# Kernel optimization log

Measured on AMD Instinct MI355X. Metric: run time of the kernel, lower is better.

## Reference

```python
import math
import jax, jax.numpy as jnp
from jax import lax

D_MODEL = 1024
BATCH = 8
SEQ = 2048
DEPTH = 1
DEC_BATCH = 32
DEC_SEQ = 32
PAST_LEN = 4096

CHUNK = 64
Q_BLOCK = 128
D_INNER = 2 * D_MODEL
SSM_HEAD_DIM = 64
SSM_HEADS = D_INNER // SSM_HEAD_DIM
SSM_GROUPS = 8
HEADS_PER_GROUP = SSM_HEADS // SSM_GROUPS
SSM_STATE = 128
CONV_WIDTH = 4
CONV_DIM = D_INNER + 2 * SSM_GROUPS * SSM_STATE
MLA_HEADS = 16
QK_NOPE = 128
QK_ROPE = 64
V_HEAD = 128
Q_RANK = 512
KV_RANK = 512
ROPE_THETA = 10000.0
ATTN_SCALE = (QK_NOPE + QK_ROPE) ** -0.5
D_FF = 4 * D_MODEL
RMS_EPS = 1e-6
LN_EPS = 1e-5
ALPHA = (2 * DEPTH) ** 0.25
BETA = (8 * DEPTH) ** -0.25
IN_SPLITS = [2 * D_MODEL,
             2 * D_MODEL + D_INNER,
             2 * D_MODEL + D_INNER + CONV_DIM,
             2 * D_MODEL + D_INNER + CONV_DIM + SSM_HEADS,
             2 * D_MODEL + D_INNER + CONV_DIM + SSM_HEADS + Q_RANK]
IN_COLS = 2 * D_MODEL + D_INNER + CONV_DIM + SSM_HEADS + Q_RANK + KV_RANK + QK_ROPE


def _rmsnorm(t):
    tf = t.astype(jnp.float32)
    return (tf * lax.rsqrt(jnp.mean(tf * tf, axis=-1, keepdims=True) + RMS_EPS)).astype(t.dtype)


def _layernorm(t, g, b):
    tf = t.astype(jnp.float32)
    mu = jnp.mean(tf, axis=-1, keepdims=True)
    var = jnp.mean(jnp.square(tf - mu), axis=-1, keepdims=True)
    return ((tf - mu) * lax.rsqrt(var + LN_EPS)).astype(t.dtype) * g + b


def _rope(t, pos):
    inv = ROPE_THETA ** (-jnp.arange(0, QK_ROPE, 2, dtype=jnp.float32) / QK_ROPE)
    ang = pos.astype(jnp.float32)[:, None] * inv[None, :]
    cos = jnp.cos(ang)[None, :, None, :].astype(t.dtype)
    sin = jnp.sin(ang)[None, :, None, :].astype(t.dtype)
    t1, t2 = jnp.split(t, 2, axis=-1)
    return jnp.concatenate([t1 * cos - t2 * sin, t1 * sin + t2 * cos], axis=-1)


def _causal_conv(xbc, conv_state, conv_w, conv_b):
    L = xbc.shape[1]
    xp = jnp.concatenate([conv_state, xbc], axis=1)
    out = conv_b + sum(xp[:, k:k + L] * conv_w[k] for k in range(CONV_WIDTH))
    return jax.nn.silu(out), xp[:, L:]


def _ssd(xh, dt, a, bm, cm, s0, chunk):
    bsz, L = xh.shape[:2]
    nc = L // chunk

    def blocks(t):
        return jnp.moveaxis(t.reshape(bsz, nc, chunk, *t.shape[2:]), 1, 0)

    causal = jnp.tril(jnp.ones((chunk, chunk), dtype=bool))[None, :, :, None, None]

    def step(s, inp):
        xc, dtc, bc, cc = inp
        dtype = xc.dtype
        acum = jnp.cumsum((dtc * a).astype(jnp.float32), axis=1)
        seg = jnp.where(causal, acum[:, :, None] - acum[:, None, :], -jnp.inf)
        xdt = xc * dtc[..., None]
        cb = jnp.einsum('bign,bjgn->bijg', cc, bc)
        y = jnp.einsum('bijg,bijgr,bjgrp->bigrp', cb, jnp.exp(seg).astype(dtype), xdt)
        y = y + jnp.einsum('bign,bgrpn->bigrp', cc, s) * jnp.exp(acum).astype(dtype)[..., None]
        w_end = jnp.exp(acum[:, -1:] - acum).astype(dtype)
        s_new = (s * jnp.exp(acum[:, -1]).astype(dtype)[..., None, None]
                 + jnp.einsum('bjgr,bjgn,bjgrp->bgrpn', w_end, bc, xdt))
        return s_new.astype(s.dtype), y

    s_fin, ys = lax.scan(step, s0, (blocks(xh), blocks(dt), blocks(bm), blocks(cm)))
    return jnp.moveaxis(ys, 0, 1).reshape(xh.shape), s_fin


def _mla_attend(q_nope, q_pe, ckv, kpe, w_uk, w_uv, q_pos, k_pos):
    q_lat = jnp.einsum('bqhd,chd->bqhc', q_nope, w_uk)
    s = (jnp.einsum('bqhc,bkc->bhqk', q_lat, ckv)
         + jnp.einsum('bqhr,bkr->bhqk', q_pe, kpe)).astype(jnp.float32) * ATTN_SCALE
    mask = (k_pos[None, :] // CHUNK) <= (q_pos[:, None] // CHUNK)
    p = jax.nn.softmax(jnp.where(mask[None, None], s, -jnp.inf), axis=-1).astype(ckv.dtype)
    o_lat = jnp.einsum('bhqk,bkc->bqhc', p, ckv)
    return jnp.einsum('bqhc,chv->bqhv', o_lat, w_uv)


def _layer(x, pos0, lp, past):
    bsz, L, _ = x.shape
    dtype = x.dtype
    proj = x @ lp['w_in']
    gate_pre, z, xbc, dt_raw, q_a, kv_a = jnp.split(proj, IN_SPLITS, axis=-1)
    g_ssm, g_mla = jnp.split(jax.nn.sigmoid(gate_pre + lp['b_gate']), 2, axis=-1)
    pos = pos0 + jnp.arange(L, dtype=jnp.int32)

    if past is None:
        conv_state = jnp.zeros((bsz, CONV_WIDTH - 1, CONV_DIM), dtype)
        s0 = jnp.zeros((bsz, SSM_GROUPS, HEADS_PER_GROUP, SSM_HEAD_DIM, SSM_STATE), dtype)
        chunk = CHUNK
    else:
        conv_state = past['conv']
        s0 = past['ssm'].reshape(bsz, SSM_GROUPS, HEADS_PER_GROUP, SSM_HEAD_DIM, SSM_STATE)
        chunk = L
    xbc, conv_new = _causal_conv(xbc, conv_state, lp['conv_w'], lp['conv_b'])
    xs, bm, cm = jnp.split(xbc, [D_INNER, D_INNER + SSM_GROUPS * SSM_STATE], axis=-1)
    xh = xs.reshape(bsz, L, SSM_GROUPS, HEADS_PER_GROUP, SSM_HEAD_DIM)
    bm = bm.reshape(bsz, L, SSM_GROUPS, SSM_STATE)
    cm = cm.reshape(bsz, L, SSM_GROUPS, SSM_STATE)
    dt = jax.nn.softplus(dt_raw + lp['dt_bias']).reshape(bsz, L, SSM_GROUPS, HEADS_PER_GROUP)
    a = -jnp.exp(lp['a_log']).reshape(SSM_GROUPS, HEADS_PER_GROUP)
    yh, s_fin = _ssd(xh, dt, a, bm, cm, s0, chunk)
    yh = yh + xh * lp['d_skip'].reshape(SSM_GROUPS, HEADS_PER_GROUP, 1)
    yg = (yh.reshape(bsz, L, D_INNER) * jax.nn.silu(z)).reshape(bsz, L, SSM_GROUPS, D_INNER // SSM_GROUPS)
    yg = _rmsnorm(yg).reshape(bsz, L, D_INNER) * lp['ssm_norm_g']
    y_ssm = yg @ lp['w_ssm_proj']

    q = ((_rmsnorm(q_a) * lp['q_norm_g']) @ lp['w_q_b']).reshape(bsz, L, MLA_HEADS, QK_NOPE + QK_ROPE)
    q_nope, q_pe = jnp.split(q, [QK_NOPE], axis=-1)
    q_pe = _rope(q_pe, pos)
    ckv, kpe = jnp.split(kv_a, [KV_RANK], axis=-1)
    ckv = _rmsnorm(ckv) * lp['kv_norm_g']
    kpe = _rope(kpe[:, :, None, :], pos)[:, :, 0, :]
    if past is None:
        def block(i):
            q0 = i * Q_BLOCK
            return _mla_attend(lax.dynamic_slice_in_dim(q_nope, q0, Q_BLOCK, axis=1),
                               lax.dynamic_slice_in_dim(q_pe, q0, Q_BLOCK, axis=1),
                               ckv, kpe, lp['w_uk'], lp['w_uv'],
                               q0 + jnp.arange(Q_BLOCK, dtype=jnp.int32), pos)
        o = lax.map(block, jnp.arange(L // Q_BLOCK, dtype=jnp.int32))
        o = jnp.moveaxis(o, 0, 1).reshape(bsz, L, MLA_HEADS * V_HEAD)
    else:
        ckv_all = jnp.concatenate([past['ckv'], ckv], axis=1)
        kpe_all = jnp.concatenate([past['kpe'], kpe], axis=1)
        k_pos = jnp.arange(ckv_all.shape[1], dtype=jnp.int32)
        o = _mla_attend(q_nope, q_pe, ckv_all, kpe_all, lp['w_uk'], lp['w_uv'], pos, k_pos)
        o = o.reshape(bsz, L, MLA_HEADS * V_HEAD)
    y_mla = o @ lp['w_mla_proj']

    mix = (g_ssm * y_ssm + g_mla * y_mla) @ lp['w_out']
    h = _layernorm(ALPHA * x + mix, lp['ln1_g'], lp['ln1_b'])
    ff = jnp.square(jax.nn.relu(h @ lp['w_up'])) @ lp['w_down']
    y = _layernorm(ALPHA * h + ff, lp['ln2_g'], lp['ln2_b'])
    s_fin = s_fin.reshape(bsz, SSM_HEADS, SSM_HEAD_DIM, SSM_STATE)
    return y, ckv, kpe, s_fin, conv_new


def setup_inputs(seed: int = 0) -> dict:
    key = jax.random.key(seed)
    ks = jax.random.split(key, 32)
    f32 = jnp.float32
    nrm = lambda k, shape, s: jax.random.normal(k, shape, f32) * s
    dt0 = jnp.exp(jax.random.uniform(ks[8], (DEPTH, SSM_HEADS), f32) * (math.log(0.1) - math.log(0.001)) + math.log(0.001))
    return {
        'x_prompt': nrm(ks[0], (BATCH, SEQ, D_MODEL), 1.0),
        'x_sample': nrm(ks[1], (DEC_BATCH, DEC_SEQ, D_MODEL), 1.0),
        'cache_ckv': nrm(ks[2], (DEPTH, DEC_BATCH, PAST_LEN, KV_RANK), 1.0),
        'cache_kpe': nrm(ks[3], (DEPTH, DEC_BATCH, PAST_LEN, QK_ROPE), 1.0),
        'state_ssm': nrm(ks[4], (DEPTH, DEC_BATCH, SSM_HEADS, SSM_HEAD_DIM, SSM_STATE), 0.5),
        'state_conv': nrm(ks[5], (DEPTH, DEC_BATCH, CONV_WIDTH - 1, CONV_DIM), 1.0),
        'w_in': nrm(ks[6], (DEPTH, D_MODEL, IN_COLS), D_MODEL ** -0.5),
        'b_gate': nrm(ks[7], (DEPTH, 2 * D_MODEL), 0.02),
        'conv_w': nrm(ks[9], (DEPTH, CONV_WIDTH, CONV_DIM), CONV_WIDTH ** -0.5),
        'conv_b': nrm(ks[10], (DEPTH, CONV_DIM), 0.02),
        'dt_bias': dt0 + jnp.log(-jnp.expm1(-dt0)),
        'a_log': jnp.log(jax.random.uniform(ks[11], (DEPTH, SSM_HEADS), f32, 1.0, 16.0)),
        'd_skip': 1.0 + nrm(ks[12], (DEPTH, SSM_HEADS), 0.02),
        'ssm_norm_g': 1.0 + nrm(ks[13], (DEPTH, D_INNER), 0.02),
        'w_ssm_proj': nrm(ks[14], (DEPTH, D_INNER, D_MODEL), BETA * D_INNER ** -0.5),
        'q_norm_g': 1.0 + nrm(ks[15], (DEPTH, Q_RANK), 0.02),
        'w_q_b': nrm(ks[16], (DEPTH, Q_RANK, MLA_HEADS * (QK_NOPE + QK_ROPE)), Q_RANK ** -0.5),
        'kv_norm_g': 1.0 + nrm(ks[17], (DEPTH, KV_RANK), 0.02),
        'w_uk': nrm(ks[18], (DEPTH, KV_RANK, MLA_HEADS, QK_NOPE), KV_RANK ** -0.5),
        'w_uv': nrm(ks[19], (DEPTH, KV_RANK, MLA_HEADS, V_HEAD), BETA * KV_RANK ** -0.5),
        'w_mla_proj': nrm(ks[20], (DEPTH, MLA_HEADS * V_HEAD, D_MODEL), BETA * (MLA_HEADS * V_HEAD) ** -0.5),
        'w_out': nrm(ks[21], (DEPTH, D_MODEL, D_MODEL), BETA * D_MODEL ** -0.5),
        'ln1_g': 1.0 + nrm(ks[22], (DEPTH, D_MODEL), 0.02),
        'ln1_b': nrm(ks[23], (DEPTH, D_MODEL), 0.02),
        'w_up': nrm(ks[24], (DEPTH, D_MODEL, D_FF), BETA * D_MODEL ** -0.5),
        'w_down': nrm(ks[25], (DEPTH, D_FF, D_MODEL), BETA * D_FF ** -0.5),
        'ln2_g': 1.0 + nrm(ks[26], (DEPTH, D_MODEL), 0.02),
        'ln2_b': nrm(ks[27], (DEPTH, D_MODEL), 0.02),
    }


def reference(x_prompt, x_sample, cache_ckv, cache_kpe, state_ssm, state_conv,
              w_in, b_gate, conv_w, conv_b, dt_bias, a_log, d_skip, ssm_norm_g, w_ssm_proj,
              q_norm_g, w_q_b, kv_norm_g, w_uk, w_uv, w_mla_proj, w_out,
              ln1_g, ln1_b, w_up, w_down, ln2_g, ln2_b):
    yp, ys = x_prompt, x_sample
    st_p, st_s = [], []
    for i in range(DEPTH):
        lp = dict(w_in=w_in[i], b_gate=b_gate[i], conv_w=conv_w[i], conv_b=conv_b[i],
                  dt_bias=dt_bias[i], a_log=a_log[i], d_skip=d_skip[i], ssm_norm_g=ssm_norm_g[i],
                  w_ssm_proj=w_ssm_proj[i], q_norm_g=q_norm_g[i], w_q_b=w_q_b[i],
                  kv_norm_g=kv_norm_g[i], w_uk=w_uk[i], w_uv=w_uv[i], w_mla_proj=w_mla_proj[i],
# ... rest of the reference not shown
```

## Files before the change

kernel.hip:

```cpp
#include <hip/hip_runtime.h>
#include <cstdio>
#include <cstdint>

#ifndef MK_PER_PHASE
#define MK_PER_PHASE 0
#endif

#ifndef DIAG_REP
#define DIAG_REP 0
#endif
#ifndef DIAG_DUP_G1
#define DIAG_DUP_G1 1
#define DIAG_DUP_G2 1
#define DIAG_DUP_SSD 1
#define DIAG_DUP_ATT 0
#define DIAG_SMODE 0
#define DIAG_PMODE 0
#endif
#define NREP(k) (((DIAG_REP >> (k)) & 1) ? 2 : 1)
#define LAS __attribute__((address_space(3)))
#define GAS __attribute__((address_space(1)))
typedef unsigned short bf16_t;
typedef short bf16x8 __attribute__((ext_vector_type(8)));
typedef float f32x4 __attribute__((ext_vector_type(4)));
// ... 13 lines not shown
constexpr size_t O_YP = 0, O_YS = 16777216, O_CKVP = 17825792, O_KPEP = 26214400, O_SSMP = 27262976, O_CONVP = 29360128,
                 O_CKVS = 29458432, O_KPES = 29982720, O_SSMS = 30048256, O_CONVS = 38436864;

constexpr size_t MiB = 1u << 20;
constexpr size_t WS_CTL = 0, CTL_ZERO_BYTES = 1 * MiB;
constexpr size_t WS_ROPE = 1 * MiB;
constexpr size_t WS_WIN = 2 * MiB, WS_WQ = 21 * MiB, WS_WUK = 24 * MiB, WS_WUV = 26 * MiB, WS_BQL = 28 * MiB, WS_WUKB = 32 * MiB,
                 WS_WQL = 35 * MiB, WS_WSSM = 43 * MiB, WS_WMLA = 47 * MiB, WS_WOUT = 51 * MiB, WS_WUP = 53 * MiB, WS_WDOWN = 61 * MiB;
constexpr size_t WS_XBC = 72 * MiB;
constexpr size_t WS_Z = 208 * MiB;
constexpr size_t WS_G = 276 * MiB;
constexpr size_t WS_SMALL = 344 * MiB;
constexpr size_t WS_KN = 344 * MiB, WS_V = 408 * MiB;
constexpr size_t WS_XB = 472 * MiB;
constexpr size_t WS_QAN = 472 * MiB, WS_CKVN = 489 * MiB;
constexpr size_t WS_Q = 506 * MiB;
constexpr size_t WS_U = 506 * MiB, WS_HB = 540 * MiB;
constexpr size_t WS_QLAT = 608 * MiB;
constexpr size_t WS_YZ = 624 * MiB;
constexpr size_t WS_O = 692 * MiB;
constexpr size_t WS_KPER = 760 * MiB, WS_DT = 763 * MiB, WS_SSQ = 766 * MiB;
constexpr size_t WS_CACHE = 769 * MiB;
constexpr int KVLEN = PAST + DEC_SEQ;
constexpr size_t WS_END = 916 * MiB;
constexpr size_t WS_A1 = WS_XBC, WS_T1 = WS_Z, WS_V2 = WS_Z, WS_HF = WS_G;

constexpr int CW_BAR = 4096;
constexpr int CW_QUEUE = 16384;

constexpr int LDS_BYTES = 147456;
constexpr int LDSCTL_OFF = LDS_BYTES - 512, MISC_OFF = LDSCTL_OFF + 320;
constexpr int NWAVES = 8, NTHREADS = 512;

#define LDS_WAIT() asm volatile("s_waitcnt lgkmcnt(0)" ::: "memory")
#define VM_WAIT() asm volatile("s_waitcnt vmcnt(0)" ::: "memory")
__device__ __forceinline__ unsigned f2bf(float f) { unsigned u = __builtin_bit_cast(unsigned, f); return (u + 0x7fffu + ((u >> 16) & 1u)) >> 16; }
__device__ __forceinline__ unsigned pk2(float lo, float hi) { return f2bf(lo) | (f2bf(hi) << 16); }
__device__ __forceinline__ float bf2f(unsigned short b) { return __builtin_bit_cast(float, (unsigned)b << 16); }
__device__ __forceinline__ float bflo(unsigned w) { return __builtin_bit_cast(float, w << 16); }
__device__ __forceinline__ float bfhi(unsigned w) { return __builtin_bit_cast(float, w & 0xffff0000u); }
__device__ __forceinline__ float wave_sum(float v) {
#pragma unroll
    for (int o = 1; o < 64; o <<= 1) v += __shfl_xor(v, o);
    return v;
}
__device__ __forceinline__ float sigmoidf_(float x) { return __builtin_amdgcn_rcpf(1.f + __builtin_amdgcn_exp2f(-1.4426950408889634f * x)); }
__device__ __forceinline__ float siluf_(float x) { return x * __builtin_amdgcn_rcpf(1.f + __builtin_amdgcn_exp2f(-1.4426950408889634f * x)); }
// ... 357 lines not shown
          const f32x4 a = k0 * rk * gk0, b = k1 * rk * gk1;
          *(u32x2*)(o + 4 * lane) = (u32x2){pk2(a.x, a.y), pk2(a.z, a.w)}; *(u32x2*)(o + 256 + 4 * lane) = (u32x2){pk2(b.x, b.y), pk2(b.z, b.w)};
          float* fo = (m < MP) ? F.out + O_CKVP + (size_t)m * 512 : F.out + O_CKVS + (size_t)(m - MP) * 512;
          *(f32x4*)(fo + 4 * lane) = a; *(f32x4*)(fo + 256 + 4 * lane) = b;
          if (m >= MP) { bf16_t* cr = (bf16_t*)(ws + WS_CACHE) + ((size_t)((m - MP) >> 5) * KVLEN + PAST + ((m - MP) & 31)) * 576;
              *(u32x2*)(cr + 4 * lane) = (u32x2){pk2(a.x, a.y), pk2(a.z, a.w)}; *(u32x2*)(cr + 256 + 4 * lane) = (u32x2){pk2(b.x, b.y), pk2(b.z, b.w)}; } }
        const int pidx = (m < MP) ? (m & 2047) : 2048 + ((m - MP) & 31);
        if (lane < 32) {
            const float t1 = srow[1024 + lane], t2 = srow[1056 + lane]; const float c = ct[pidx * 32 + lane], s = st[pidx * 32 + lane];
            const float o1 = t1 * c - t2 * s, o2 = t1 * s + t2 * c;
            float* fo = (m < MP) ? F.out + O_KPEP + (size_t)m * 64 : F.out + O_KPES + (size_t)(m - MP) * 64;
            fo[lane] = o1; fo[32 + lane] = o2;
            bf16_t* o = (bf16_t*)(ws + WS_KPER) + (size_t)m * 64; o[lane] = (bf16_t)f2bf(o1); o[32 + lane] = (bf16_t)f2bf(o2);
            if (m >= MP) { bf16_t* cr = (bf16_t*)(ws + WS_CACHE) + ((size_t)((m - MP) >> 5) * KVLEN + PAST + ((m - MP) & 31)) * 576 + 512; cr[lane] = (bf16_t)f2bf(o1); cr[32 + lane] = (bf16_t)f2bf(o2); }
        } else {
            const int hh = lane - 32; const float x = srow[1088 + hh] + dtb[hh];
            const float sp = (x > 20.f) ? x : log1pf(expf(x));
            ((float*)(ws + WS_DT))[(size_t)m * 32 + hh] = sp;
        }
    }
}


namespace ssd {
constexpr int SC = 272, SX = 144;
constexpr int L_CT = 0, L_BN = L_CT + 64 * SC, L_SB = L_BN + 64 * SC, L_XT = L_SB + 64 * SC, L_XS = L_XT + 64 * SX, L_MM = L_XS + 64 * SX, L_YO = L_MM + 64 * SX,
              L_RX = L_YO + 64 * SX, L_RB = L_RX + 67 * 128, L_RC = L_RB + 67 * 256, L_SCAL = L_RC + 67 * 256, L_END = L_SCAL + 2048;
static_assert(L_END <= LDSCTL_OFF, "ssd LDS map");
typedef short v4i16 __attribute__((ext_vector_type(4)));
__device__ __forceinline__ v4i16 tr16(LAS const unsigned char* p) { return __builtin_amdgcn_ds_read_tr16_b64_v4i16((LAS v4i16*)p); }
__device__ __forceinline__ float conv4(float b, float w0, float w1, float w2, float w3, float x0, float x1, float x2, float x3) { return b + w0 * x0 + w1 * x1 + w2 * x2 + w3 * x3; }
}
__device__ __forceinline__ void ssd_item(Frame& F, const Args& args, int item) {
    using namespace ssd;
    LAS unsigned char* lds = F.lds;
    int tid_o = F.tid; asm volatile("" : "+v"(tid_o));
    const int tid = tid_o, lane = tid & 63, w = F.wave, g = lane >> 4, c16 = lane & 15;
    const bool sample = item >= 256;
    const int bb = sample ? (item - 256) >> 5 : item >> 5, h = item & 31, grp = h >> 2;
    const int nchunks = sample ? 1 : 32, nvalid = sample ? 32 : 64;
    const int rowbase = sample ? MP + bb * 32 : bb * 2048;
    unsigned char* ws = F.ws;
    const bf16_t* xbc = (const bf16_t*)(ws + WS_XBC); const bf16_t* zbuf = (const bf16_t*)(ws + WS_Z); const float* dtbuf = (const float*)(ws + WS_DT);
    const float* conv_w = args.in[8]; const float* conv_b = args.in[9];
    const float a_h = -__expf(args.in[11][h]); const float d_h = args.in[12][h];
    const int xch = h * 64 + (tid & 63);
    const float xw0 = conv_w[xch], xw1 = conv_w[4096 + xch], xw2 = conv_w[8192 + xch], xw3 = conv_w[12288 + xch], xbias = conv_b[xch];
    const int cg8 = tid & 15; const bool isC = tid >= 256; const int bcch = (isC ? 3072 : 2048) + grp * 128 + cg8 * 8;
    float bw[4][8], bbias[8];
#pragma unroll
    for (int e = 0; e < 8; ++e) { bbias[e] = conv_b[bcch + e];
#pragma unroll
        for (int k = 0; k < 4; ++k) bw[k][e] = conv_w[k * 4096 + bcch + e]; }
    const int it = w >> 1, half = w & 1;
    f32x4 st[4];
#pragma unroll
    for (int nt = 0; nt < 4; ++nt) st[nt] = (f32x4){0.f, 0.f, 0.f, 0.f};
    if (sample) {
        const float* s0 = args.in[4] + ((size_t)(bb * 32 + h) * 64) * 128;
#pragma unroll
        for (int nt = 0; nt < 4; ++nt)
#pragma unroll
            for (int r = 0; r < 4; ++r) st[nt][r] = s0[(size_t)(16 * it + 4 * g + r) * 128 + 16 * (4 * half + nt) + c16];
    }
    __syncthreads();
#pragma unroll
    for (int nt = 0; nt < 4; ++nt)
#pragma unroll
        for (int r = 0; r < 4; ++r) *(LAS bf16_t*)(lds + L_SB + (16 * it + 4 * g + r) * SC + (16 * (4 * half + nt) + c16) * 2) = (bf16_t)f2bf(st[nt][r]);

    u32x4 px, pb[2], pc[2], ph; float pdt; unsigned short pz[2][4];
    const int prow = tid >> 3, ppx = tid & 7;
    const int brow = tid >> 4, bpc = tid & 15;
    auto prefetch = [&](int c) {
        const int t0 = c * 64; const size_t r0 = (size_t)(rowbase + t0);
        const u32x4 zero4 = (u32x4){0u, 0u, 0u, 0u};
        px = (prow < nvalid) ? *(const u32x4*)(xbc + (r0 + prow) * 4096 + h * 64 + ppx * 8) : zero4;
#pragma unroll
        for (int q = 0; q < 2; ++q) { const int rr = brow + 32 * q;
            pb[q] = (rr < nvalid) ? *(const u32x4*)(xbc + (r0 + rr) * 4096 + 2048 + grp * 128 + bpc * 8) : zero4;
            pc[q] = (rr < nvalid) ? *(const u32x4*)(xbc + (r0 + rr) * 4096 + 3072 + grp * 128 + bpc * 8) : zero4; }
        ph = zero4;
        if (tid < 120) { const int hr = tid / 40, pp = tid % 40;
            const int col = (pp < 8) ? h * 64 + pp * 8 : (pp < 24) ? 2048 + grp * 128 + (pp - 8) * 8 : 3072 + grp * 128 + (pp - 24) * 8;
            if (sample) { const float* sc = args.in[5] + ((size_t)bb * 3 + hr) * 4096 + col; const f32x4 a = *(const f32x4*)sc, b2 = *(const f32x4*)(sc + 4);
                ph = (u32x4){pk2(a.x, a.y), pk2(a.z, a.w), pk2(b2.x, b2.y), pk2(b2.z, b2.w)}; }
            else if (c > 0) ph = *(const u32x4*)(xbc + (r0 - 3 + hr) * 4096 + col); }
        pdt = 0.f; if (tid < nvalid) pdt = dtbuf[(r0 + tid) * 32 + h];
#pragma unroll
        for (int pt = 0; pt < 2; ++pt)
#pragma unroll
            for (int r = 0; r < 4; ++r) { const int i = 16 * it + 4 * g + r; pz[pt][r] = (i < nvalid) ? zbuf[(r0 + i) * 2048 + h * 64 + 16 * (2 * half + pt) + c16] : (unsigned short)0; }
    };
    prefetch(0);
    for (int c = 0; c < nchunks; ++c) {
        const size_t r0 = (size_t)(rowbase + c * 64);
        *(LAS u32x4*)(lds + L_RX + (3 + prow) * 128 + ppx * 16) = px;
#pragma unroll
        for (int q = 0; q < 2; ++q) { *(LAS u32x4*)(lds + L_RB + (3 + brow + 32 * q) * 256 + bpc * 16) = pb[q]; *(LAS u32x4*)(lds + L_RC + (3 + brow + 32 * q) * 256 + bpc * 16) = pc[q]; }
        if (tid < 120) { const int hr = tid / 40, pp = tid % 40;
            if (pp < 8) *(LAS u32x4*)(lds + L_RX + hr * 128 + pp * 16) = ph;
            else if (pp < 24) *(LAS u32x4*)(lds + L_RB + hr * 256 + (pp - 8) * 16) = ph;
            else *(LAS u32x4*)(lds + L_RC + hr * 256 + (pp - 24) * 16) = ph; }
        unsigned short zc[2][4];
#pragma unroll
        for (int pt = 0; pt < 2; ++pt)
#pragma unroll
            for (int r = 0; r < 4; ++r) zc[pt][r] = pz[pt][r];
        if (w == 0) {
            const float dtj = pdt; float x = dtj * a_h;
#pragma unroll
            for (int o = 1; o < 64; o <<= 1) { const float t = __shfl_up(x, o); if (lane >= o) x += t; }
            const float tot = __shfl(x, 63);
            LAS float* sc = (LAS float*)(lds + L_SCAL);
            sc[lane] = dtj; sc[64 + lane] = x; sc[128 + lane] = dtj * __expf(tot - x); if (lane == 0) sc[192] = __expf(tot);
        }
        if (c + 1 < nchunks) prefetch(c + 1);
        __syncthreads();
        {
            LAS const float* sc = (LAS const float*)(lds + L_SCAL);
            {
                const int jg = tid >> 6, p = tid & 63; float xr[11];
#pragma unroll
                for (int q = 0; q < 11; ++q) xr[q] = bf2f(*(LAS const bf16_t*)(lds + L_RX + (8 * jg + q) * 128 + p * 2));
                float o[8], os[8];
#pragma unroll
                for (int q = 0; q < 8; ++q) { const float v = siluf_(conv4(xbias, xw0, xw1, xw2, xw3, xr[q], xr[q + 1], xr[q + 2], xr[q + 3])); o[q] = v; os[q] = v * sc[128 + 8 * jg + q]; }
                *(LAS u32x4*)(lds + L_XT + p * SX + jg * 16) = (u32x4){pk2(o[0], o[1]), pk2(o[2], o[3]), pk2(o[4], o[5]), pk2(o[6], o[7])};
                *(LAS u32x4*)(lds + L_XS + p * SX + jg * 16) = (u32x4){pk2(os[0], os[1]), pk2(os[2], os[3]), pk2(os[4], os[5]), pk2(os[6], os[7])};
            }
            {
                LAS const unsigned char* rsrc = lds + (isC ? L_RC : L_RB); LAS unsigned char* rdst = lds + (isC ? L_CT : L_BN);
#pragma unroll 1
                for (int q = 0; q < 4; ++q) {
                    const int tok = ((tid >> 4) & 15) + 16 * q;
                    u32x4 rb[4];
#pragma unroll
                    for (int k = 0; k < 4; ++k) rb[k] = *(LAS const u32x4*)(rsrc + (tok + k) * 256 + cg8 * 16);
                    float ob[8];
#pragma unroll
                    for (int e = 0; e < 8; ++e) {
                        float xb[4];
#pragma unroll
                        for (int k = 0; k < 4; ++k) { const unsigned wb = rb[k][e >> 1]; xb[k] = (e & 1) ? bfhi(wb) : bflo(wb); }
                        ob[e] = siluf_(conv4(bbias[e], bw[0][e], bw[1][e], bw[2][e], bw[3][e], xb[0], xb[1], xb[2], xb[3]));
                    }
                    *(LAS u32x4*)(rdst + tok * SC + cg8 * 16) = (u32x4){pk2(ob[0], ob[1]), pk2(ob[2], ob[3]), pk2(ob[4], ob[5]), pk2(ob[6], ob[7])};
                }
            }
        }
        __syncthreads();
        f32x4 acc1[2], acc3[2];
        {
            bf16x8 ca[4];
#pragma unroll
            for (int ks = 0; ks < 4; ++ks) ca[ks] = *(LAS const bf16x8*)(lds + L_CT + (16 * it + c16) * SC + (32 * ks + 8 * g) * 2);
#pragma unroll
            for (int t2 = 0; t2 < 2; ++t2) { const int jt = 2 * half + t2; f32x4 a1 = (f32x4){0.f, 0.f, 0.f, 0.f}, a3 = (f32x4){0.f, 0.f, 0.f, 0.f};
#pragma unroll
                for (int ks = 0; ks < 4; ++ks) {
                    const bf16x8 bfr = *(LAS const bf16x8*)(lds + L_BN + (16 * jt + c16) * SC + (32 * ks + 8 * g) * 2);
                    const bf16x8 sfr = *(LAS const bf16x8*)(lds + L_SB + (16 * jt + c16) * SC + (32 * ks + 8 * g) * 2);
                    a1 = __builtin_amdgcn_mfma_f32_16x16x32_bf16(ca[ks], bfr, a1, 0, 0, 0);
                    a3 = __builtin_amdgcn_mfma_f32_16x16x32_bf16(ca[ks], sfr, a3, 0, 0, 0);
                }
                acc1[t2] = a1; acc3[t2] = a3; }
        }
        LAS const float* sc = (LAS const float*)(lds + L_SCAL);
        const f32x4 acum_i = *(LAS const f32x4*)(sc + 64 + 16 * it + 4 * g);
        {
#pragma unroll
            for (int t2 = 0; t2 < 2; ++t2) { const int j = 16 * (2 * half + t2) + c16; const float acj = sc[64 + j], dtj = sc[j];
#pragma unroll
                for (int r = 0; r < 4; ++r) { const int i = 16 * it + 4 * g + r; const float v = (j <= i) ? acc1[t2][r] * __expf(acum_i[r] - acj) * dtj : 0.f;
                    *(LAS bf16_t*)(lds + L_MM + i * SX + j * 2) = (bf16_t)f2bf(v); } }
        }
        {
            const float dec = sc[192];
            bf16x8 xa[2];
#pragma unroll
            for (int ks = 0; ks < 2; ++ks) xa[ks] = *(LAS const bf16x8*)(lds + L_XS + (16 * it + c16) * SX + (32 * ks + 8 * g) * 2);
#pragma unroll
            for (int nt = 0; nt < 4; ++nt) { f32x4 a4 = st[nt] * dec; const int n0 = 16 * (4 * half + nt);
#pragma unroll
                for (int ks = 0; ks < 2; ++ks) {
                    LAS const unsigned char* tp = lds + L_BN + (32 * ks + 8 * g + (c16 >> 2)) * SC + (n0 + 4 * (c16 & 3)) * 2;
                    const v4i16 lo = tr16(tp), hi = tr16(tp + 4 * SC);
                    const bf16x8 bfr = (bf16x8){lo[0], lo[1], lo[2], lo[3], hi[0], hi[1], hi[2], hi[3]};
                    a4 = __builtin_amdgcn_mfma_f32_16x16x32_bf16(xa[ks], bfr, a4, 0, 0, 0);
                }
                st[nt] = a4; }
        }
        __syncthreads();
        {
            bf16x8 ma[2];
#pragma unroll
            for (int ks = 0; ks < 2; ++ks) ma[ks] = *(LAS const bf16x8*)(lds + L_MM + (16 * it + c16) * SX + (32 * ks + 8 * g) * 2);
            float ea[4];
#pragma unroll
            for (int r = 0; r < 4; ++r) ea[r] = __expf(acum_i[r]);
            float ss[4] = {0.f, 0.f, 0.f, 0.f};
#pragma unroll
            for (int t2 = 0; t2 < 2; ++t2) { const int p = 16 * (2 * half + t2) + c16;
                f32x4 y = (f32x4){acc3[t2][0] * ea[0], acc3[t2][1] * ea[1], acc3[t2][2] * ea[2], acc3[t2][3] * ea[3]};
#pragma unroll
                for (int ks = 0; ks < 2; ++ks) { const bf16x8 xfr = *(LAS const bf16x8*)(lds + L_XT + p * SX + (32 * ks + 8 * g) * 2);
                    y = __builtin_amdgcn_mfma_f32_16x16x32_bf16(ma[ks], xfr, y, 0, 0, 0); }
                const u32x2 xi = *(LAS const u32x2*)(lds + L_XT + p * SX + (16 * it + 4 * g) * 2);
                const float xv[4] = {bflo(xi.x), bfhi(xi.x), bflo(xi.y), bfhi(xi.y)};
#pragma unroll
                for (int r = 0; r < 4; ++r) { const float yy = (y[r] + d_h * xv[r]) * siluf_(bf2f(zc[t2][r])); ss[r] += yy * yy;
                    *(LAS bf16_t*)(lds + L_YO + (16 * it + 4 * g + r) * SX + p * 2) = (bf16_t)f2bf(yy); }
            }
#pragma unroll
            for (int r = 0; r < 4; ++r) { float v = ss[r]; v += __shfl_xor(v, 1); v += __shfl_xor(v, 2); v += __shfl_xor(v, 4); v += __shfl_xor(v, 8); ss[r] = v; }
            if (c16 == 0) *(LAS f32x4*)(lds + L_SCAL + 1024 + half * 256 + (16 * it + 4 * g) * 4) = (f32x4){ss[0], ss[1], ss[2], ss[3]};
#pragma unroll
            for (int nt = 0; nt < 4; ++nt)
#pragma unroll
                for (int r = 0; r < 4; ++r) *(LAS bf16_t*)(lds + L_SB + (16 * it + 4 * g + r) * SC + (16 * (4 * half + nt) + c16) * 2) = (bf16_t)f2bf(st[nt][r]);
        }
        __syncthreads();
        {
            const int row = tid >> 3, pc8 = tid & 7;
            if (row < nvalid) { const u32x4 v = *(LAS const u32x4*)(lds + L_YO + row * SX + pc8 * 16);
                *(u32x4*)((bf16_t*)(ws + WS_YZ) + (r0 + row) * 2048 + h * 64 + pc8 * 8) = v; }
            if (tid < nvalid) { LAS const float* pp = (LAS const float*)(lds + L_SCAL + 1024); ((float*)(ws + WS_SSQ))[(r0 + tid) * 32 + h] = pp[tid] + pp[64 + tid]; }
        }
    }
    {
        float* so = sample ? F.out + O_SSMS + ((size_t)(bb * 32 + h) * 64) * 128 : F.out + O_SSMP + ((size_t)(bb * 32 + h) * 64) * 128;
#pragma unroll
        for (int nt = 0; nt < 4; ++nt)
#pragma unroll
            for (int r = 0; r < 4; ++r) so[(size_t)(16 * it + 4 * g + r) * 128 + 16 * (4 * half + nt) + c16] = st[nt][r];
    }
    __syncthreads();
}


namespace att {
typedef float f32x16 __attribute__((ext_vector_type(16)));
typedef short v4i16 __attribute__((ext_vector_type(4)));
__device__ __forceinline__ v4i16 tr16(LAS const unsigned char* p) { return __builtin_amdgcn_ds_read_tr16_b64_v4i16((LAS v4i16*)p); }
constexpr float QSCALE = 0.07216878364870322f * 1.4426950408889634f;
constexpr int PK_STR = 400, PV_STR = 320, PK_BYTES = 64 * PK_STR, PV_BYTES = 64 * PV_STR, PBUF = PK_BYTES + PV_BYTES;
static_assert(2 * PBUF <= LDSCTL_OFF, "prompt attention LDS");
constexpr int SK_STR = 1040, SK_MAIN = 32 * SK_STR, SK_TAIL = 32 * 128, SK_BUF = SK_MAIN + SK_TAIL;
constexpr int SQ_STR = 528, SQ_WAVE = 16 * SQ_STR, SQ_OFF = 2 * SK_BUF;
static_assert(SQ_OFF + 8 * SQ_WAVE <= LDSCTL_OFF, "sample attention LDS");
__device__ __forceinline__ unsigned pkbf(float lo, float hi) { return pg8::cvt_pk_bf16(lo, hi); }
__device__ __forceinline__ void glds16(const void* gsrc, unsigned lds_dst) { unsigned keep;
    asm volatile("s_mov_b32 %0, m0\n\ts_mov_b32 m0, %2\n\ts_nop 0\n\tglobal_load_lds_dwordx4 %1, off\n\ts_mov_b32 m0, %0" : "=&s"(keep) : "v"(gsrc), "s"(lds_dst) : "memory"); }
__device__ __forceinline__ void glds16s(const void* sbase, unsigned voff, unsigned lds_dst) { unsigned keep;
    asm volatile("s_mov_b32 %0, m0\n\ts_mov_b32 m0, %2\n\ts_nop 4\n\tglobal_load_lds_dwordx4 %1, %3\n\ts_mov_b32 m0, %0" : "=&s"(keep) : "v"(voff), "s"(lds_dst), "s"(sbase) : "memory"); }
}

template <int MODE> __device__ __forceinline__ void attn_prompt_unit(Frame& F, int b, int h, int qb) {
    using namespace att;
    LAS unsigned char* lds = F.lds; unsigned char* ws = F.ws;
    int tid_o = F.tid; asm volatile("" : "+v"(tid_o));
    const int tid = tid_o, lane = tid & 63, w = F.wave, r32 = lane & 31, hi = lane >> 5, i16 = lane & 15, gi = lane >> 4;
// ... 406 lines not shown
#endif
    const int lo = args.ph_lo, hi = args.ph_hi;
#define IN(k) (lo <= (k) && (k) < hi)
#define BOTH(k) (IN(k) && IN((k) + 1))

    if (IN(0)) { for (int rep = 0; rep < NREP(0); ++rep) { p0_prologue(F, args); if (BOTH(0)) GRID_BAR(); } }
    if (IN(1)) {
        unsigned char* ws = args.ws;
        {
            pg8::SegOrder S; S.nseg = 1; S.G = F.G; S.c = (int)blockIdx.x; S.dup = 1;
            S.s[0] = pg8::Seg{(const char*)(ws + WS_XB), (const char*)(ws + WS_WIN), M / 256, NPROJ / 256, 0, (M / 256) * (NPROJ / 256), (size_t)256 * 1024 * 2, (size_t)256 * 1024 * 2};
            S.total = S.s[0].count; S.dup = DIAG_DUP_G1;
            EpiProj E{ws, args.out};
            pg8::gemm_phase<EpiProj, pg8::SegOrder>(F.lds, 1024, 1024, 1024, S, E);
        }
        {
            pg8::WqlOrder S{(const char*)(ws + WS_WUKB), (const char*)(ws + WS_BQL), F.G, (int)blockIdx.x};
            bf16_t* wq = (bf16_t*)(ws + WS_WQL); EpiStore E{wq, wq, wq, wq, 512, 512, 512, 512};
            pg8::gemm_phase<EpiStore, pg8::WqlOrder>(F.lds, 256, 2048, 256, S, E);
        }
        if (BOTH(1)) GRID_BAR();
    }
    if (IN(2)) { p1b_rows(F, args);
        if (BOTH(2)) GRID_BAR(); }
    if (IN(3)) {
        unsigned char* ws = args.ws;
        for (int item = F.vcu; item < 1280 + (DIAG_DUP_SSD == 2 ? 1280 : DIAG_DUP_SSD == 3 ? 256 : DIAG_DUP_SSD == 4 ? 1024 : 0); item += F.G) ssd_item(F, args, item < 1280 ? item : (DIAG_DUP_SSD == 4 ? item - 1024 : item - 1280));
        {
            pg8::SegOrder S; S.nseg = 4; S.G = F.G; S.c = (int)blockIdx.x; S.dup = DIAG_DUP_G2;
            const size_t pt = (size_t)256 * 512 * 2;
            S.s[0] = pg8::Seg{(const char*)(ws + WS_QAN), (const char*)(ws + WS_WQ), M / 256, 12, 0, (M / 256) * 12, pt, pt};
            S.s[1] = pg8::Seg{(const char*)(ws + WS_CKVN), (const char*)(ws + WS_WUK), MP / 256, 8, 816, 512, pt, pt};
            S.s[2] = pg8::Seg{(const char*)(ws + WS_CKVN), (const char*)(ws + WS_WUV), MP / 256, 8, 1328, 512, pt, pt};
            S.s[3] = pg8::Seg{(const char*)(ws + WS_QAN) + (size_t)MP * 512 * 2, (const char*)(ws + WS_WQL), MS / 256, 32, 1840, 128, pt, pt};
            S.total = 1968;
            EpiStore E{(bf16_t*)(ws + WS_Q), (bf16_t*)(ws + WS_KN), (bf16_t*)(ws + WS_V), (bf16_t*)(ws + WS_QLAT), 3072, 2048, 2048, 8192};
            pg8::gemm_phase<EpiStore, pg8::SegOrder>(F.lds, 512, 512, 512, S, E);
        }
        if (BOTH(3)) GRID_BAR();
    }
    if (IN(4)) for (int rep = 0; rep < NREP(4); ++rep) {
        const int NITEMS = 128 + 1024 + (rep ? 0 : M / 256);
        for (;;) {
            __syncthreads();
            if (F.tid == 0) MISC[0] = __hip_atomic_fetch_add(ctl + CW_QUEUE + 64 * rep, 1u, __ATOMIC_RELAXED, __HIP_MEMORY_SCOPE_AGENT);
            __syncthreads();
// ... 102 lines not shown
```

Measured before the change: 2.066 ms.

## Precompute causal conv+SiLU in separate phase, simplify SSD chunk prologue

Moves the depthwise causal conv and SiLU on xBC out of the per-head SSD item into a standalone grid-strided conv pass in phase 2, which writes activated x and B/C into new workspace buffers. Previously each head recomputed the B/C conv for its group, once per head in the group. The SSD item now loads the precomputed activations directly. It also computes the dt cumsum redundantly in every wave via shuffles instead of in wave 0 through LDS, which removes one barrier per chunk, and it reads transposed X fragments with ds_read_tr. The cost is an extra global write and read of the activations, plus a larger workspace.

```diff
diff --git a/kernel.hip b/kernel.hip
--- a/kernel.hip
+++ b/kernel.hip
@@ -59,7 +59,9 @@
 constexpr size_t WS_KPER = 760 * MiB, WS_DT = 763 * MiB, WS_SSQ = 766 * MiB;
 constexpr size_t WS_CACHE = 769 * MiB;
 constexpr int KVLEN = PAST + DEC_SEQ;
-constexpr size_t WS_END = 916 * MiB;
+constexpr size_t WS_XACT = 692 * MiB;
+constexpr size_t WS_BCACT = 916 * MiB;
+constexpr size_t WS_END = 984 * MiB;
 constexpr size_t WS_A1 = WS_XBC, WS_T1 = WS_Z, WS_V2 = WS_Z, WS_HF = WS_G;
 
 constexpr int CW_BAR = 4096;
@@ -463,14 +465,51 @@
 }
 
 
+__device__ __forceinline__ void conv_item(Frame& F, const Args& args, int item) {
+    int tid_o = F.tid; asm volatile("" : "+v"(tid_o));
+    const int tid = tid_o, rb = item >> 3, sl = item & 7, ch = sl * 512 + (tid & 63) * 8, r0 = rb * 64 + (tid >> 6) * 8;
+    unsigned char* ws = F.ws; const bf16_t* xbc = (const bf16_t*)(ws + WS_XBC);
+    const float* conv_w = args.in[8]; const float* conv_b = args.in[9];
+    float wv[4][8], bv[8];
+#pragma unroll
+    for (int k = 0; k < 4; ++k) { const f32x4 a = *(const f32x4*)(conv_w + k * 4096 + ch), c = *(const f32x4*)(conv_w + k * 4096 + ch + 4);
+        wv[k][0] = a[0]; wv[k][1] = a[1]; wv[k][2] = a[2]; wv[k][3] = a[3]; wv[k][4] = c[0]; wv[k][5] = c[1]; wv[k][6] = c[2]; wv[k][7] = c[3]; }
+    { const f32x4 a = *(const f32x4*)(conv_b + ch), c = *(const f32x4*)(conv_b + ch + 4); bv[0] = a[0]; bv[1] = a[1]; bv[2] = a[2]; bv[3] = a[3]; bv[4] = c[0]; bv[5] = c[1]; bv[6] = c[2]; bv[7] = c[3]; }
+    float h0[8], h1[8], h2[8];
+    const bool prompt = r0 < MP; const int t0 = prompt ? (r0 & 2047) : ((r0 - MP) & 31);
+    u32x4 hv[3];
+    if (t0 == 0) {
+        if (prompt) { hv[0] = hv[1] = hv[2] = (u32x4){0u, 0u, 0u, 0u}; }
+        else { const float* sc = args.in[5] + (size_t)((r0 - MP) >> 5) * 3 * 4096 + ch;
+#pragma unroll
+            for (int k = 0; k < 3; ++k) { const f32x4 a = *(const f32x4*)(sc + k * 4096), c = *(const f32x4*)(sc + k * 4096 + 4); hv[k] = (u32x4){pk2(a.x, a.y), pk2(a.z, a.w), pk2(c.x, c.y), pk2(c.z, c.w)}; } }
+    } else {
+#pragma unroll
+        for (int k = 0; k < 3; ++k) hv[k] = *(const u32x4*)(xbc + (size_t)(r0 - 3 + k) * 4096 + ch);
+    }
+#pragma unroll
+    for (int e = 0; e < 4; ++e) { h0[2 * e] = bflo(hv[0][e]); h0[2 * e + 1] = bfhi(hv[0][e]); h1[2 * e] = bflo(hv[1][e]); h1[2 * e + 1] = bfhi(hv[1][e]); h2[2 * e] = bflo(hv[2][e]); h2[2 * e + 1] = bfhi(hv[2][e]); }
+    u32x4 rv[8];
+#pragma unroll
+    for (int i = 0; i < 8; ++i) rv[i] = *(const u32x4*)(xbc + (size_t)(r0 + i) * 4096 + ch);
+    bf16_t* dst = (ch < 2048) ? (bf16_t*)(ws + WS_XACT) + (size_t)r0 * 2048 + ch : (bf16_t*)(ws + WS_BCACT) + (size_t)r0 * 2048 + (ch - 2048);
+#pragma unroll
+    for (int i = 0; i < 8; ++i) {
+        float x[8], o[8];
+#pragma unroll
+        for (int e = 0; e < 4; ++e) { x[2 * e] = bflo(rv[i][e]); x[2 * e + 1] = bfhi(rv[i][e]); }
+#pragma unroll
+        for (int e = 0; e < 8; ++e) { o[e] = siluf_(bv[e] + wv[0][e] * h0[e] + wv[1][e] * h1[e] + wv[2][e] * h2[e] + wv[3][e] * x[e]); h0[e] = h1[e]; h1[e] = h2[e]; h2[e] = x[e]; }
+        *(u32x4*)(dst + (size_t)i * 2048) = (u32x4){pk2(o[0], o[1]), pk2(o[2], o[3]), pk2(o[4], o[5]), pk2(o[6], o[7])};
+    }
+}
+
 namespace ssd {
 constexpr int SC = 272, SX = 144;
-constexpr int L_CT = 0, L_BN = L_CT + 64 * SC, L_SB = L_BN + 64 * SC, L_XT = L_SB + 64 * SC, L_XS = L_XT + 64 * SX, L_MM = L_XS + 64 * SX, L_YO = L_MM + 64 * SX,
-              L_RX = L_YO + 64 * SX, L_RB = L_RX + 67 * 128, L_RC = L_RB + 67 * 256, L_SCAL = L_RC + 67 * 256, L_END = L_SCAL + 2048;
+constexpr int L_CT = 0, L_BN = L_CT + 64 * SC, L_SB = L_BN + 64 * SC, L_XT = L_SB + 64 * SC, L_XS = L_XT + 64 * SX, L_MM = L_XS + 64 * SX, L_YO = L_MM + 64 * SX, L_SCAL = L_YO + 64 * SX, L_END = L_SCAL + 1024;
 static_assert(L_END <= LDSCTL_OFF, "ssd LDS map");
 typedef short v4i16 __attribute__((ext_vector_type(4)));
 __device__ __forceinline__ v4i16 tr16(LAS const unsigned char* p) { return __builtin_amdgcn_ds_read_tr16_b64_v4i16((LAS v4i16*)p); }
-__device__ __forceinline__ float conv4(float b, float w0, float w1, float w2, float w3, float x0, float x1, float x2, float x3) { return b + w0 * x0 + w1 * x1 + w2 * x2 + w3 * x3; }
 }
 __device__ __forceinline__ void ssd_item(Frame& F, const Args& args, int item) {
     using namespace ssd;
@@ -482,17 +521,8 @@
     const int nchunks = sample ? 1 : 32, nvalid = sample ? 32 : 64;
     const int rowbase = sample ? MP + bb * 32 : bb * 2048;
     unsigned char* ws = F.ws;
-    const bf16_t* xbc = (const bf16_t*)(ws + WS_XBC); const bf16_t* zbuf = (const bf16_t*)(ws + WS_Z); const float* dtbuf = (const float*)(ws + WS_DT);
-    const float* conv_w = args.in[8]; const float* conv_b = args.in[9];
+    const bf16_t* xact = (const bf16_t*)(ws + WS_XACT); const bf16_t* bcact = (const bf16_t*)(ws + WS_BCACT); const bf16_t* zbuf = (const bf16_t*)(ws + WS_Z); const float* dtbuf = (const float*)(ws + WS_DT);
     const float a_h = -__expf(args.in[11][h]); const float d_h = args.in[12][h];
-    const int xch = h * 64 + (tid & 63);
-    const float xw0 = conv_w[xch], xw1 = conv_w[4096 + xch], xw2 = conv_w[8192 + xch], xw3 = conv_w[12288 + xch], xbias = conv_b[xch];
-    const int cg8 = tid & 15; const bool isC = tid >= 256; const int bcch = (isC ? 3072 : 2048) + grp * 128 + cg8 * 8;
-    float bw[4][8], bbias[8];
-#pragma unroll
-    for (int e = 0; e < 8; ++e) { bbias[e] = conv_b[bcch + e];
-#pragma unroll
-        for (int k = 0; k < 4; ++k) bw[k][e] = conv_w[k * 4096 + bcch + e]; }
     const int it = w >> 1, half = w & 1;
     f32x4 st[4];
 #pragma unroll
@@ -510,24 +540,17 @@
 #pragma unroll
         for (int r = 0; r < 4; ++r) *(LAS bf16_t*)(lds + L_SB + (16 * it + 4 * g + r) * SC + (16 * (4 * half + nt) + c16) * 2) = (bf16_t)f2bf(st[nt][r]);
 
-    u32x4 px, pb[2], pc[2], ph; float pdt; unsigned short pz[2][4];
-    const int prow = tid >> 3, ppx = tid & 7;
-    const int brow = tid >> 4, bpc = tid & 15;
+    u32x4 px, pb[2], pc[2]; float pdt; unsigned short pz[2][4];
+    const int prow = tid >> 3, ppx = tid & 7, brow = tid >> 4, bpc = tid & 15;
     auto prefetch = [&](int c) {
-        const int t0 = c * 64; const size_t r0 = (size_t)(rowbase + t0);
+        const size_t r0 = (size_t)(rowbase + c * 64);
         const u32x4 zero4 = (u32x4){0u, 0u, 0u, 0u};
-        px = (prow < nvalid) ? *(const u32x4*)(xbc + (r0 + prow) * 4096 + h * 64 + ppx * 8) : zero4;
+        px = (prow < nvalid) ? *(const u32x4*)(xact + (r0 + prow) * 2048 + h * 64 + ppx * 8) : zero4;
 #pragma unroll
         for (int q = 0; q < 2; ++q) { const int rr = brow + 32 * q;
-            pb[q] = (rr < nvalid) ? *(const u32x4*)(xbc + (r0 + rr) * 4096 + 2048 + grp * 128 + bpc * 8) : zero4;
-            pc[q] = (rr < nvalid) ? *(const u32x4*)(xbc + (r0 + rr) * 4096 + 3072 + grp * 128 + bpc * 8) : zero4; }
-        ph = zero4;
-        if (tid < 120) { const int hr = tid / 40, pp = tid % 40;
-            const int col = (pp < 8) ? h * 64 + pp * 8 : (pp < 24) ? 2048 + grp * 128 + (pp - 8) * 8 : 3072 + grp * 128 + (pp - 24) * 8;
-            if (sample) { const float* sc = args.in[5] + ((size_t)bb * 3 + hr) * 4096 + col; const f32x4 a = *(const f32x4*)sc, b2 = *(const f32x4*)(sc + 4);
-                ph = (u32x4){pk2(a.x, a.y), pk2(a.z, a.w), pk2(b2.x, b2.y), pk2(b2.z, b2.w)}; }
-            else if (c > 0) ph = *(const u32x4*)(xbc + (r0 - 3 + hr) * 4096 + col); }
-        pdt = 0.f; if (tid < nvalid) pdt = dtbuf[(r0 + tid) * 32 + h];
+            pb[q] = (rr < nvalid) ? *(const u32x4*)(bcact + (r0 + rr) * 2048 + grp * 128 + bpc * 8) : zero4;
+            pc[q] = (rr < nvalid) ? *(const u32x4*)(bcact + (r0 + rr) * 2048 + 1024 + grp * 128 + bpc * 8) : zero4; }
+        pdt = (lane < nvalid) ? dtbuf[(r0 + lane) * 32 + h] : 0.f;
 #pragma unroll
         for (int pt = 0; pt < 2; ++pt)
 #pragma unroll
@@ -536,60 +559,27 @@
     prefetch(0);
     for (int c = 0; c < nchunks; ++c) {
         const size_t r0 = (size_t)(rowbase + c * 64);
-        *(LAS u32x4*)(lds + L_RX + (3 + prow) * 128 + ppx * 16) = px;
-#pragma unroll
-        for (int q = 0; q < 2; ++q) { *(LAS u32x4*)(lds + L_RB + (3 + brow + 32 * q) * 256 + bpc * 16) = pb[q]; *(LAS u32x4*)(lds + L_RC + (3 + brow + 32 * q) * 256 + bpc * 16) = pc[q]; }
-        if (tid < 120) { const int hr = tid / 40, pp = tid % 40;
-            if (pp < 8) *(LAS u32x4*)(lds + L_RX + hr * 128 + pp * 16) = ph;
-            else if (pp < 24) *(LAS u32x4*)(lds + L_RB + hr * 256 + (pp - 8) * 16) = ph;
-            else *(LAS u32x4*)(lds + L_RC + hr * 256 + (pp - 24) * 16) = ph; }
+        const float dtl = pdt; float acl = dtl * a_h;
+#pragma unroll
+        for (int o = 1; o < 64; o <<= 1) { const float t = __shfl_up(acl, o); if (lane >= o) acl += t; }
+        const float tot = __shfl(acl, 63), dec = __expf(tot);
+        const float s4l = dtl * __expf(tot - acl);
+        {
+            const float s4r = __shfl(s4l, prow);
+            *(LAS u32x4*)(lds + L_XT + prow * SX + ppx * 16) = px;
+            *(LAS u32x4*)(lds + L_XS + prow * SX + ppx * 16) = (u32x4){pk2(bflo(px[0]) * s4r, bfhi(px[0]) * s4r), pk2(bflo(px[1]) * s4r, bfhi(px[1]) * s4r), pk2(bflo(px[2]) * s4r, bfhi(px[2]) * s4r), pk2(bflo(px[3]) * s4r, bfhi(px[3]) * s4r)};
+#pragma unroll
+            for (int q = 0; q < 2; ++q) { *(LAS u32x4*)(lds + L_BN + (brow + 32 * q) * SC + bpc * 16) = pb[q]; *(LAS u32x4*)(lds + L_CT + (brow + 32 * q) * SC + bpc * 16) = pc[q]; }
+        }
         unsigned short zc[2][4];
 #pragma unroll
         for (int pt = 0; pt < 2; ++pt)
 #pragma unroll
             for (int r = 0; r < 4; ++r) zc[pt][r] = pz[pt][r];
-        if (w == 0) {
-            const float dtj = pdt; float x = dtj * a_h;
-#pragma unroll
-            for (int o = 1; o < 64; o <<= 1) { const float t = __shfl_up(x, o); if (lane >= o) x += t; }
-            const float tot = __shfl(x, 63);
-            LAS float* sc = (LAS float*)(lds + L_SCAL);
-            sc[lane] = dtj; sc[64 + lane] = x; sc[128 + lane] = dtj * __expf(tot - x); if (lane == 0) sc[192] = __expf(tot);
-        }
+        float acum_i[4];
+#pragma unroll
+        for (int r = 0; r < 4; ++r) acum_i[r] = __shfl(acl, 16 * it + 4 * g + r);
         if (c + 1 < nchunks) prefetch(c + 1);
-        __syncthreads();
-        {
-            LAS const float* sc = (LAS const float*)(lds + L_SCAL);
-            {
-                const int jg = tid >> 6, p = tid & 63; float xr[11];
-#pragma unroll
-                for (int q = 0; q < 11; ++q) xr[q] = bf2f(*(LAS const bf16_t*)(lds + L_RX + (8 * jg + q) * 128 + p * 2));
-                float o[8], os[8];
-#pragma unroll
-                for (int q = 0; q < 8; ++q) { const float v = siluf_(conv4(xbias, xw0, xw1, xw2, xw3, xr[q], xr[q + 1], xr[q + 2], xr[q + 3])); o[q] = v; os[q] = v * sc[128 + 8 * jg + q]; }
-                *(LAS u32x4*)(lds + L_XT + p * SX + jg * 16) = (u32x4){pk2(o[0], o[1]), pk2(o[2], o[3]), pk2(o[4], o[5]), pk2(o[6], o[7])};
-                *(LAS u32x4*)(lds + L_XS + p * SX + jg * 16) = (u32x4){pk2(os[0], os[1]), pk2(os[2], os[3]), pk2(os[4], os[5]), pk2(os[6], os[7])};
-            }
-            {
-                LAS const unsigned char* rsrc = lds + (isC ? L_RC : L_RB); LAS unsigned char* rdst = lds + (isC ? L_CT : L_BN);
-#pragma unroll 1
-                for (int q = 0; q < 4; ++q) {
-                    const int tok = ((tid >> 4) & 15) + 16 * q;
-                    u32x4 rb[4];
-#pragma unroll
-                    for (int k = 0; k < 4; ++k) rb[k] = *(LAS const u32x4*)(rsrc + (tok + k) * 256 + cg8 * 16);
-                    float ob[8];
-#pragma unroll
-                    for (int e = 0; e < 8; ++e) {
-                        float xb[4];
-#pragma unroll
-                        for (int k = 0; k < 4; ++k) { const unsigned wb = rb[k][e >> 1]; xb[k] = (e & 1) ? bfhi(wb) : bflo(wb); }
-                        ob[e] = siluf_(conv4(bbias[e], bw[0][e], bw[1][e], bw[2][e], bw[3][e], xb[0], xb[1], xb[2], xb[3]));
-                    }
-                    *(LAS u32x4*)(rdst + tok * SC + cg8 * 16) = (u32x4){pk2(ob[0], ob[1]), pk2(ob[2], ob[3]), pk2(ob[4], ob[5]), pk2(ob[6], ob[7])};
-                }
-            }
-        }
         __syncthreads();
         f32x4 acc1[2], acc3[2];
         {
@@ -598,37 +588,32 @@
             for (int ks = 0; ks < 4; ++ks) ca[ks] = *(LAS const bf16x8*)(lds + L_CT + (16 * it + c16) * SC + (32 * ks + 8 * g) * 2);
 #pragma unroll
             for (int t2 = 0; t2 < 2; ++t2) { const int jt = 2 * half + t2; f32x4 a1 = (f32x4){0.f, 0.f, 0.f, 0.f}, a3 = (f32x4){0.f, 0.f, 0.f, 0.f};
-#pragma unroll
-                for (int ks = 0; ks < 4; ++ks) {
-                    const bf16x8 bfr = *(LAS const bf16x8*)(lds + L_BN + (16 * jt + c16) * SC + (32 * ks + 8 * g) * 2);
-                    const bf16x8 sfr = *(LAS const bf16x8*)(lds + L_SB + (16 * jt + c16) * SC + (32 * ks + 8 * g) * 2);
-                    a1 = __builtin_amdgcn_mfma_f32_16x16x32_bf16(ca[ks], bfr, a1, 0, 0, 0);
-                    a3 = __builtin_amdgcn_mfma_f32_16x16x32_bf16(ca[ks], sfr, a3, 0, 0, 0);
-                }
+                bf16x8 bfr[4], sfr[4];
+#pragma unroll
+                for (int ks = 0; ks < 4; ++ks) { bfr[ks] = *(LAS const bf16x8*)(lds + L_BN + (16 * jt + c16) * SC + (32 * ks + 8 * g) * 2); sfr[ks] = *(LAS const bf16x8*)(lds + L_SB + (16 * jt + c16) * SC + (32 * ks + 8 * g) * 2); }
+#pragma unroll
+                for (int ks = 0; ks < 4; ++ks) { a1 = __builtin_amdgcn_mfma_f32_16x16x32_bf16(ca[ks], bfr[ks], a1, 0, 0, 0); a3 = __builtin_amdgcn_mfma_f32_16x16x32_bf16(ca[ks], sfr[ks], a3, 0, 0, 0); }
                 acc1[t2] = a1; acc3[t2] = a3; }
         }
-        LAS const float* sc = (LAS const float*)(lds + L_SCAL);
-        const f32x4 acum_i = *(LAS const f32x4*)(sc + 64 + 16 * it + 4 * g);
         {
 #pragma unroll
-            for (int t2 = 0; t2 < 2; ++t2) { const int j = 16 * (2 * half + t2) + c16; const float acj = sc[64 + j], dtj = sc[j];
+            for (int t2 = 0; t2 < 2; ++t2) { const int j = 16 * (2 * half + t2) + c16; const float acj = __shfl(acl, j), dtj = __shfl(dtl, j);
 #pragma unroll
                 for (int r = 0; r < 4; ++r) { const int i = 16 * it + 4 * g + r; const float v = (j <= i) ? acc1[t2][r] * __expf(acum_i[r] - acj) * dtj : 0.f;
                     *(LAS bf16_t*)(lds + L_MM + i * SX + j * 2) = (bf16_t)f2bf(v); } }
         }
         {
-            const float dec = sc[192];
             bf16x8 xa[2];
 #pragma unroll
-            for (int ks = 0; ks < 2; ++ks) xa[ks] = *(LAS const bf16x8*)(lds + L_XS + (16 * it + c16) * SX + (32 * ks + 8 * g) * 2);
+            for (int ks = 0; ks < 2; ++ks) { LAS const unsigned char* tp = lds + L_XS + (32 * ks + 8 * g + (c16 >> 2)) * SX + (16 * it + 4 * (c16 & 3)) * 2;
+                const v4i16 lo = tr16(tp), hi = tr16(tp + 4 * SX); xa[ks] = (bf16x8){lo[0], lo[1], lo[2], lo[3], hi[0], hi[1], hi[2], hi[3]}; }
 #pragma unroll
             for (int nt = 0; nt < 4; ++nt) { f32x4 a4 = st[nt] * dec; const int n0 = 16 * (4 * half + nt);
 #pragma unroll
                 for (int ks = 0; ks < 2; ++ks) {
                     LAS const unsigned char* tp = lds + L_BN + (32 * ks + 8 * g + (c16 >> 2)) * SC + (n0 + 4 * (c16 & 3)) * 2;
                     const v4i16 lo = tr16(tp), hi = tr16(tp + 4 * SC);
-                    const bf16x8 bfr = (bf16x8){lo[0], lo[1], lo[2], lo[3], hi[0], hi[1], hi[2], hi[3]};
-                    a4 = __builtin_amdgcn_mfma_f32_16x16x32_bf16(xa[ks], bfr, a4, 0, 0, 0);
+                    a4 = __builtin_amdgcn_mfma_f32_16x16x32_bf16(xa[ks], (bf16x8){lo[0], lo[1], lo[2], lo[3], hi[0], hi[1], hi[2], hi[3]}, a4, 0, 0, 0);
                 }
                 st[nt] = a4; }
         }
@@ -645,17 +630,17 @@
             for (int t2 = 0; t2 < 2; ++t2) { const int p = 16 * (2 * half + t2) + c16;
                 f32x4 y = (f32x4){acc3[t2][0] * ea[0], acc3[t2][1] * ea[1], acc3[t2][2] * ea[2], acc3[t2][3] * ea[3]};
 #pragma unroll
-                for (int ks = 0; ks < 2; ++ks) { const bf16x8 xfr = *(LAS const bf16x8*)(lds + L_XT + p * SX + (32 * ks + 8 * g) * 2);
-                    y = __builtin_amdgcn_mfma_f32_16x16x32_bf16(ma[ks], xfr, y, 0, 0, 0); }
-                const u32x2 xi = *(LAS const u32x2*)(lds + L_XT + p * SX + (16 * it + 4 * g) * 2);
-                const float xv[4] = {bflo(xi.x), bfhi(xi.x), bflo(xi.y), bfhi(xi.y)};
-#pragma unroll
-                for (int r = 0; r < 4; ++r) { const float yy = (y[r] + d_h * xv[r]) * siluf_(bf2f(zc[t2][r])); ss[r] += yy * yy;
-                    *(LAS bf16_t*)(lds + L_YO + (16 * it + 4 * g + r) * SX + p * 2) = (bf16_t)f2bf(yy); }
+                for (int ks = 0; ks < 2; ++ks) { LAS const unsigned char* tp = lds + L_XT + (32 * ks + 8 * g + (c16 >> 2)) * SX + (16 * (2 * half + t2) + 4 * (c16 & 3)) * 2;
+                    const v4i16 lo = tr16(tp), hi = tr16(tp + 4 * SX);
+                    y = __builtin_amdgcn_mfma_f32_16x16x32_bf16(ma[ks], (bf16x8){lo[0], lo[1], lo[2], lo[3], hi[0], hi[1], hi[2], hi[3]}, y, 0, 0, 0); }
+#pragma unroll
+                for (int r = 0; r < 4; ++r) { const int i = 16 * it + 4 * g + r; const float xv = bf2f(*(LAS const bf16_t*)(lds + L_XT + i * SX + p * 2));
+                    const float yy = (y[r] + d_h * xv) * siluf_(bf2f(zc[t2][r])); ss[r] += yy * yy;
+                    *(LAS bf16_t*)(lds + L_YO + i * SX + p * 2) = (bf16_t)f2bf(yy); }
             }
 #pragma unroll
             for (int r = 0; r < 4; ++r) { float v = ss[r]; v += __shfl_xor(v, 1); v += __shfl_xor(v, 2); v += __shfl_xor(v, 4); v += __shfl_xor(v, 8); ss[r] = v; }
-            if (c16 == 0) *(LAS f32x4*)(lds + L_SCAL + 1024 + half * 256 + (16 * it + 4 * g) * 4) = (f32x4){ss[0], ss[1], ss[2], ss[3]};
+            if (c16 == 0) *(LAS f32x4*)(lds + L_SCAL + half * 256 + (16 * it + 4 * g) * 4) = (f32x4){ss[0], ss[1], ss[2], ss[3]};
 #pragma unroll
             for (int nt = 0; nt < 4; ++nt)
 #pragma unroll
@@ -666,7 +651,7 @@
             const int row = tid >> 3, pc8 = tid & 7;
             if (row < nvalid) { const u32x4 v = *(LAS const u32x4*)(lds + L_YO + row * SX + pc8 * 16);
                 *(u32x4*)((bf16_t*)(ws + WS_YZ) + (r0 + row) * 2048 + h * 64 + pc8 * 8) = v; }
-            if (tid < nvalid) { LAS const float* pp = (LAS const float*)(lds + L_SCAL + 1024); ((float*)(ws + WS_SSQ))[(r0 + tid) * 32 + h] = pp[tid] + pp[64 + tid]; }
+            if (tid < nvalid) { LAS const float* pp = (LAS const float*)(lds + L_SCAL); ((float*)(ws + WS_SSQ))[(r0 + tid) * 32 + h] = pp[tid] + pp[64 + tid]; }
         }
     }
     {
@@ -678,7 +663,6 @@
     }
     __syncthreads();
 }
-
 
 namespace att {
 typedef float f32x16 __attribute__((ext_vector_type(16)));
@@ -1131,6 +1115,7 @@
         if (BOTH(1)) GRID_BAR();
     }
     if (IN(2)) { p1b_rows(F, args);
+        for (int item = F.vcu; item < (M / 64) * 8; item += F.G) conv_item(F, args, item);
         if (BOTH(2)) GRID_BAR(); }
     if (IN(3)) {
         unsigned char* ws = args.ws;
```

After: 2.050 ms. Within noise of the previous version (-0.8%).
